# Optimization experiments

Measured on AMD Instinct MI355X. Metric: run time of the kernel, lower is better.

Reference implementation:

```python
import jax
import jax.numpy as jnp
from jax import lax
import numpy as np

D_MODEL = 1024
BATCH = 2
SEQ = 8192
DEPTH = 1

MEM_LEN = 256
ROPE_THETA = 500000.0
LN_EPS = 1e-5
ALPHA = (2.0 * DEPTH) ** 0.25
BETA = (8.0 * DEPTH) ** -0.25
GMLP_WIDTH = D_MODEL
GMLP_GROUPS = 8
GMLP_CHUNK = 128
NSA_HEADS = 16
NSA_HEAD_DIM = D_MODEL // NSA_HEADS
NSA_KV_HEADS = 4
NSA_GROUP = NSA_HEADS // NSA_KV_HEADS
NSA_KV_DIM = NSA_KV_HEADS * NSA_HEAD_DIM
ROT_DIM = NSA_HEAD_DIM // 4
CMP_BLOCK = 32
CMP_STRIDE = 16
CMP_HIDDEN = 4 * NSA_HEAD_DIM
SLC_BLOCK = 64
N_SELECT = 16
WINDOW = 512
Q_BLOCK = 128
XATTN_HEADS = 4
XATTN_HEAD_DIM = D_MODEL // XATTN_HEADS
D_FF = 4 * D_MODEL
IN_SIZES = (GMLP_WIDTH, GMLP_WIDTH, NSA_HEADS * NSA_HEAD_DIM, 6 * NSA_KV_DIM, 3 * NSA_HEADS, D_MODEL, D_MODEL)
IN_COLS = sum(IN_SIZES)


def layer_norm(x, g, b):
    xf = x.astype(jnp.float32)
    mu = jnp.mean(xf, axis=-1, keepdims=True)
    var = jnp.mean(jnp.square(xf - mu), axis=-1, keepdims=True)
    y = (xf - mu) * lax.rsqrt(var + LN_EPS) * g.astype(jnp.float32) + b.astype(jnp.float32)
    return y.astype(x.dtype)


def masked_softmax(s, mask):
    s = jnp.where(mask, s.astype(jnp.float32), -1e30)
    p = jax.nn.softmax(s, axis=-1)
    return jnp.where(mask, p, 0.0)


def partial_rope(x, pos):
    half = ROT_DIM // 2
    inv = ROPE_THETA ** (-jnp.arange(half, dtype=jnp.float32) / half)
    ang = pos.astype(jnp.float32)[..., None] * inv
    cos = jnp.cos(ang)[:, :, None, :]
    sin = jnp.sin(ang)[:, :, None, :]
    xf = x.astype(jnp.float32)
    x1, x2, rest = xf[..., :half], xf[..., half:ROT_DIM], xf[..., ROT_DIM:]
    out = jnp.concatenate([x1 * cos - x2 * sin, x2 * cos + x1 * sin, rest], axis=-1)
    return out.astype(x.dtype)


def gmlp_spatial_gating(u, v, ln_g, ln_b, w_s, b_s):
    B, S, C = v.shape
    v = layer_norm(v, ln_g, ln_b)
    vg = v.reshape(B, S // GMLP_CHUNK, GMLP_CHUNK, GMLP_GROUPS, C // GMLP_GROUPS)
    w = jnp.tril(w_s)
    mixed = jnp.einsum('gts,bnsgc->bntgc', w, vg) + b_s.T[None, None, :, :, None]
    return u * mixed.reshape(B, S, C)


def compress_blocks(k, pe, w1, b1, w2, b2):
    B, S = k.shape[:2]
    n_cmp = (S - CMP_BLOCK) // CMP_STRIDE + 1
    idx = CMP_STRIDE * np.arange(n_cmp)[:, None] + np.arange(CMP_BLOCK)[None, :]
    blocks = k[:, idx] + pe[None, None, :, None, :]
    flat = blocks.transpose(0, 1, 3, 2, 4).reshape(B, n_cmp, NSA_KV_HEADS, CMP_BLOCK * NSA_HEAD_DIM)
    h = jax.nn.gelu(flat @ w1 + b1)
    return h @ w2 + b2


def nsa_attention(q, k_cmp, v_cmp, k_slc, v_slc, k_win, v_win, g_nsa, positions,
                  cmp_k_pe, cmp_k_w1, cmp_k_b1, cmp_k_w2, cmp_k_b2,
                  cmp_v_pe, cmp_v_w1, cmp_v_b1, cmp_v_w2, cmp_v_b2):
    B, S = q.shape[:2]
    dt = q.dtype
    n_cmp = (S - CMP_BLOCK) // CMP_STRIDE + 1
    n_slc = S // SLC_BLOCK
    n_sel = min(N_SELECT, n_slc)
    n_qb = S // Q_BLOCK
    scale = NSA_HEAD_DIM ** -0.5

    q = partial_rope(q, positions).reshape(B, S, NSA_KV_HEADS, NSA_GROUP, NSA_HEAD_DIM)
    k_slc = partial_rope(k_slc, positions)
    k_win = partial_rope(k_win, positions)
    cmp_start = CMP_STRIDE * np.arange(n_cmp)
    cmp_end = cmp_start + CMP_BLOCK - 1
    kc = partial_rope(compress_blocks(k_cmp, cmp_k_pe, cmp_k_w1, cmp_k_b1, cmp_k_w2, cmp_k_b2), positions[:, cmp_end])
    vc = compress_blocks(v_cmp, cmp_v_pe, cmp_v_w1, cmp_v_b1, cmp_v_w2, cmp_v_b2)

    slc_start = SLC_BLOCK * np.arange(n_slc)
    overlap = jnp.asarray(((cmp_start[:, None] <= slc_start[None, :] + SLC_BLOCK - 1)
                           & (cmp_end[:, None] >= slc_start[None, :])).astype(np.float32))

    ks_blocks = k_slc.reshape(B, n_slc, SLC_BLOCK, NSA_KV_HEADS, NSA_HEAD_DIM).transpose(0, 3, 1, 2, 4)
    vs_blocks = v_slc.reshape(B, n_slc, SLC_BLOCK, NSA_KV_HEADS, NSA_HEAD_DIM).transpose(0, 3, 1, 2, 4)
    pad = ((0, 0), (WINDOW, 0), (0, 0), (0, 0))
    kw_pad = jnp.pad(k_win, pad)
    vw_pad = jnp.pad(v_win, pad)
    gates = jax.nn.sigmoid(g_nsa.astype(jnp.float32)).astype(dt).reshape(B, S, NSA_KV_HEADS, NSA_GROUP, 3)
    b_ix = jnp.arange(B)[:, None, None, None]
    h_ix = jnp.arange(NSA_KV_HEADS)[None, :, None, None]
    cmp_end_j = jnp.asarray(cmp_end)
    blk = jnp.arange(n_slc)
    m_sel = n_sel * SLC_BLOCK

    def query_block(qb):
        q0 = qb * Q_BLOCK
        t = q0 + jnp.arange(Q_BLOCK)
        qblk = lax.dynamic_slice_in_dim(q, q0, Q_BLOCK, axis=1)
        gblk = lax.dynamic_slice_in_dim(gates, q0, Q_BLOCK, axis=1)
        s_c = jnp.einsum('bqhgd,bnhd->bhgqn', qblk, kc) * scale
        p_c = masked_softmax(s_c, cmp_end_j[None, :] <= t[:, None])
        o_c = jnp.einsum('bhgqn,bnhd->bqhgd', p_c.astype(dt), vc)
        p_slc = jnp.einsum('bhgqn,nj->bhqj', p_c, overlap)
        cur = t // SLC_BLOCK
        valid = blk[None, :] <= cur[:, None]
        forced = (blk[None, :] == 0) | (blk[None, :] == cur[:, None]) | (blk[None, :] == cur[:, None] - 1)
        score = jnp.where(forced, jnp.inf, jnp.where(valid, p_slc, -jnp.inf))
        _, sel = lax.top_k(score, n_sel)
        k_sel = ks_blocks[b_ix, h_ix, sel].reshape(B, NSA_KV_HEADS, Q_BLOCK, m_sel, NSA_HEAD_DIM)
        v_sel = vs_blocks[b_ix, h_ix, sel].reshape(B, NSA_KV_HEADS, Q_BLOCK, m_sel, NSA_HEAD_DIM)
        kpos = (sel[..., None] * SLC_BLOCK + jnp.arange(SLC_BLOCK)).reshape(B, NSA_KV_HEADS, 1, Q_BLOCK, m_sel)
        s_s = jnp.einsum('bqhgd,bhqmd->bhgqm', qblk, k_sel) * scale
        p_s = masked_softmax(s_s, kpos <= t[:, None])
        o_s = jnp.einsum('bhgqm,bhqmd->bqhgd', p_s.astype(dt), v_sel)
        kw = lax.dynamic_slice_in_dim(kw_pad, q0, Q_BLOCK + WINDOW, axis=1)
        vw = lax.dynamic_slice_in_dim(vw_pad, q0, Q_BLOCK + WINDOW, axis=1)
        kpos_w = q0 - WINDOW + jnp.arange(Q_BLOCK + WINDOW)
        diff = t[:, None] - kpos_w[None, :]
        mask_w = (diff >= 0) & (diff < WINDOW) & (kpos_w[None, :] >= 0)
        s_w = jnp.einsum('bqhgd,bkhd->bhgqk', qblk, kw) * scale
        p_w = masked_softmax(s_w, mask_w)
        o_w = jnp.einsum('bhgqk,bkhd->bqhgd', p_w.astype(dt), vw)
        return gblk[..., 0:1] * o_c + gblk[..., 1:2] * o_s + gblk[..., 2:3] * o_w

    o = lax.map(query_block, jnp.arange(n_qb))
    return o.transpose(1, 0, 2, 3, 4, 5).reshape(B, S, NSA_HEADS * NSA_HEAD_DIM)


def memory_cross_attention(h, mem, w_q, w_kv, w_o):
    B, S, _ = h.shape
    M = mem.shape[1]
    q = (h @ w_q).reshape(B, S, XATTN_HEADS, XATTN_HEAD_DIM)
    k, v = jnp.split(mem @ w_kv, 2, axis=-1)
    k = k.reshape(B, M, XATTN_HEADS, XATTN_HEAD_DIM)
    v = v.reshape(B, M, XATTN_HEADS, XATTN_HEAD_DIM)
    s = jnp.einsum('bshd,bmhd->bhsm', q, k).astype(jnp.float32) * (XATTN_HEAD_DIM ** -0.5)
    p = jax.nn.softmax(s, axis=-1).astype(h.dtype)
    o = jnp.einsum('bhsm,bmhd->bshd', p, v).reshape(B, S, D_MODEL)
    return o @ w_o


def setup_inputs(seed: int = 0) -> dict:
    key = jax.random.key(seed)
    ks = iter(jax.random.split(key, 48))
    L = DEPTH

    def nrm(shape, scale):
        return scale * jax.random.normal(next(ks), shape, jnp.float32)

    def gain(shape):
        return 1.0 + nrm(shape, 0.02)

    fl = CMP_BLOCK * NSA_HEAD_DIM
    return {
        'x': nrm((BATCH, SEQ, D_MODEL), 1.0),
        'mem': nrm((BATCH, MEM_LEN, D_MODEL), 1.0),
        'positions': jnp.broadcast_to(jnp.arange(SEQ, dtype=jnp.int32), (BATCH, SEQ)),
        'ln_in_g': gain((D_MODEL,)),
        'ln_in_b': nrm((D_MODEL,), 0.02),
        'w_in': nrm((L, D_MODEL, IN_COLS), D_MODEL ** -0.5),
        'gmlp_ln_g': gain((L, GMLP_WIDTH)),
        'gmlp_ln_b': nrm((L, GMLP_WIDTH), 0.02),
        'gmlp_ws': nrm((L, GMLP_GROUPS, GMLP_CHUNK, GMLP_CHUNK), GMLP_CHUNK ** -0.5),
        'gmlp_bs': gain((L, GMLP_GROUPS, GMLP_CHUNK)),
        'cmp_k_pe': nrm((L, CMP_BLOCK, NSA_HEAD_DIM), 0.02),
        'cmp_k_w1': nrm((L, fl, CMP_HIDDEN), fl ** -0.5),
        'cmp_k_b1': nrm((L, CMP_HIDDEN), 0.02),
        'cmp_k_w2': nrm((L, CMP_HIDDEN, NSA_HEAD_DIM), CMP_HIDDEN ** -0.5),
        'cmp_k_b2': nrm((L, NSA_HEAD_DIM), 0.02),
        'cmp_v_pe': nrm((L, CMP_BLOCK, NSA_HEAD_DIM), 0.02),
        'cmp_v_w1': nrm((L, fl, CMP_HIDDEN), fl ** -0.5),
        'cmp_v_b1': nrm((L, CMP_HIDDEN), 0.02),
        'cmp_v_w2': nrm((L, CMP_HIDDEN, NSA_HEAD_DIM), CMP_HIDDEN ** -0.5),
        'cmp_v_b2': nrm((L, NSA_HEAD_DIM), 0.02),
        'w_out': nrm((L, D_MODEL, D_MODEL), BETA * D_MODEL ** -0.5),
        'ln1_g': gain((L, D_MODEL)),
        'ln1_b': nrm((L, D_MODEL), 0.02),
        'w_xq': nrm((L, D_MODEL, D_MODEL), D_MODEL ** -0.5),
        'w_xkv': nrm((L, D_MODEL, 2 * D_MODEL), D_MODEL ** -0.5),
        'w_xo': nrm((L, D_MODEL, D_MODEL), BETA * D_MODEL ** -0.5),
        'ln2_g': gain((L, D_MODEL)),
        'ln2_b': nrm((L, D_MODEL), 0.02),
        'w_ff1': nrm((L, D_MODEL, D_FF), D_MODEL ** -0.5),
        'w_ff2': nrm((L, D_FF, D_MODEL), BETA * D_FF ** -0.5),
        'ln3_g': gain((L, D_MODEL)),
        'ln3_b': nrm((L, D_MODEL), 0.02),
    }


def reference(x, mem, positions, ln_in_g, ln_in_b, w_in, gmlp_ln_g, gmlp_ln_b, gmlp_ws, gmlp_bs,
              cmp_k_pe, cmp_k_w1, cmp_k_b1, cmp_k_w2, cmp_k_b2,
              cmp_v_pe, cmp_v_w1, cmp_v_b1, cmp_v_w2, cmp_v_b2,
              w_out, ln1_g, ln1_b, w_xq, w_xkv, w_xo, ln2_g, ln2_b, w_ff1, w_ff2, ln3_g, ln3_b):
    B, S, _ = x.shape
    split_idx = [int(c) for c in np.cumsum(IN_SIZES)[:-1]]
    h = layer_norm(x, ln_in_g, ln_in_b)
    for l in range(DEPTH):
        z = h @ w_in[l]
        u, v, q, kv, g_nsa, g_a, g_b = jnp.split(z, split_idx, axis=-1)
        y_a = gmlp_spatial_gating(jax.nn.gelu(u), jax.nn.gelu(v), gmlp_ln_g[l], gmlp_ln_b[l], gmlp_ws[l], gmlp_bs[l])
        k_cmp, v_cmp, k_slc, v_slc, k_win, v_win = [
            t.reshape(B, S, NSA_KV_HEADS, NSA_HEAD_DIM) for t in jnp.split(kv, 6, axis=-1)]
# ... rest of the reference not shown
```

## Files before the change

kernel.hip:

```cpp
#include <hip/hip_runtime.h>
#include <hip/hip_cooperative_groups.h>
#include <cstdio>
#include <cstdint>
namespace cg = cooperative_groups;

#define LAS __attribute__((address_space(3)))
typedef unsigned short bf16_t;
typedef short bf16x8 __attribute__((ext_vector_type(8)));
typedef float f32x4 __attribute__((ext_vector_type(4)));
typedef float f32x2 __attribute__((ext_vector_type(2)));
typedef unsigned u32x4 __attribute__((ext_vector_type(4)));
typedef unsigned u32x2 __attribute__((ext_vector_type(2)));

__device__ __forceinline__ unsigned f2bf(float f) { unsigned u = __builtin_bit_cast(unsigned, f); return (u + 0x7fffu + ((u >> 16) & 1u)) >> 16; }
__device__ __forceinline__ unsigned pk2(float lo, float hi) { return f2bf(lo) | (f2bf(hi) << 16); }
__device__ __forceinline__ float bflo(unsigned w) { return __builtin_bit_cast(float, w << 16); }
__device__ __forceinline__ float bfhi(unsigned w) { return __builtin_bit_cast(float, w & 0xffff0000u); }
__device__ __forceinline__ float bf1(bf16_t h) { return __builtin_bit_cast(float, ((unsigned)h) << 16); }
__device__ __forceinline__ float gelu_t(float x) { const float u = x * (1.f + 0.044715f * x * x); const float e = __builtin_amdgcn_exp2f(-2.3022081986f * u); return x * __builtin_amdgcn_rcpf(1.f + e); }
__device__ __forceinline__ float sigm(float x) { return __builtin_amdgcn_rcpf(1.f + __builtin_amdgcn_exp2f(-1.4426950409f * x)); }
__device__ __forceinline__ float wave_sum(float v) {
#pragma unroll
    for (int o = 1; o < 64; o <<= 1) v += __shfl_xor(v, o);
    return v;
// ... 71 lines not shown
        voffA[i] = (unsigned)(R * lda + C) * 2u; voffB[i] = (unsigned)(Rb * K + C) * 2u; }
    const size_t kstep = (size_t)(BK * 2);
    const size_t hstepA = (size_t)HALF * lda * 2, hstepB = (size_t)HALF * K * 2;
    const size_t tstepA = 2 * hstepA, tstepB = 2 * hstepB;
    const unsigned ldsw = (unsigned)wid * 1024u;
    const int aoff = lds_byte(wr * 64 + fr, fq * 8), boff = lds_byte(wc * 32 + fr, fq * 8);
#define PG8_SA(b, h) (((b) * 2 + (h)) * HTB)
#define PG8_SB(b, h) ((4 + (b) * 2 + (h)) * HTB)
#define PG8_STAGE(bufoff, gbase, voff) do { _Pragma("unroll") for (int _i = 0; _i < 2; ++_i) \
        __builtin_amdgcn_global_load_lds((const unsigned*)((const char*)(gbase) + (voff)[_i]), (LAS unsigned*)(lds + (bufoff) + ldsw + _i * 8192), 16, 0, 0); } while (0)
#define PG8_LDA(dst, b, h) do { _Pragma("unroll") for (int m = 0; m < 4; ++m) _Pragma("unroll") for (int k = 0; k < 2; ++k) dst[m][k] = *(const LAS bf16x8*)(lds + PG8_SA(b, h) + aoff + m * 2048 + k * 1024); } while (0)
#define PG8_LDB(dst, b, h) do { _Pragma("unroll") for (int n = 0; n < 2; ++n) _Pragma("unroll") for (int k = 0; k < 2; ++k) dst[n][k] = *(const LAS bf16x8*)(lds + PG8_SB(b, h) + boff + n * 2048 + k * 1024); } while (0)
#define PG8_MMA(ai, bj, At, Bt) do { __builtin_amdgcn_s_setprio(1); _Pragma("unroll") for (int m = 0; m < 4; ++m) _Pragma("unroll") for (int n = 0; n < 2; ++n) _Pragma("unroll") for (int k = 0; k < 2; ++k) \
        acc[ai][bj][m][n] = __builtin_amdgcn_mfma_f32_16x16x32_bf16(Bt[n][k], At[m][k], acc[ai][bj][m][n], 0, 0, 0); __builtin_amdgcn_s_setprio(0); } while (0)
#define PG8_WAIT_V(n) asm volatile("s_waitcnt vmcnt(" #n ")" ::: "memory")
#define PG8_WAIT_L(n) asm volatile("s_waitcnt lgkmcnt(" #n ")" ::: "memory")
#define PG8_BAR __builtin_amdgcn_s_barrier()
#define PG8_SCHED __builtin_amdgcn_sched_barrier(0)
    Unit cur, nxt; int ui = 0;
    if (!S.next(0, cur)) return;
    f32x4 acc[2][2][4][2];
#pragma unroll
    for (int a = 0; a < 2; ++a)
#pragma unroll
        for (int b = 0; b < 2; ++b)
#pragma unroll
            for (int m = 0; m < 4; ++m)
#pragma unroll
                for (int n = 0; n < 2; ++n) acc[a][b][m][n] = (f32x4){0.f, 0.f, 0.f, 0.f};
    bf16x8 At[4][2], B0[2][2], B1[2][2];
    const char* cA = (const char*)g.A + (size_t)cur.pm * tstepA; const char* cB = (const char*)g.Bt + (size_t)cur.pn * tstepB;
    PG8_STAGE(PG8_SB(0, 0), cB, voffB); PG8_STAGE(PG8_SB(0, 1), cB + hstepB, voffB); PG8_STAGE(PG8_SA(0, 0), cA, voffA); PG8_STAGE(PG8_SA(0, 1), cA + hstepA, voffA);
    if (wr == 1) PG8_BAR;
    PG8_WAIT_V(2); PG8_BAR;
    PG8_STAGE(PG8_SB(1, 0), cB + kstep, voffB); PG8_STAGE(PG8_SA(1, 0), cA + kstep, voffA); PG8_STAGE(PG8_SB(1, 1), cB + hstepB + kstep, voffB);
    PG8_WAIT_V(6); PG8_BAR;
    for (;;) {
        const bool has_next = S.next(ui + 1, nxt);
        const char* nA = has_next ? (const char*)g.A + (size_t)nxt.pm * tstepA : cA; const char* nB = has_next ? (const char*)g.Bt + (size_t)nxt.pn * tstepB : cB;
        for (int t = 0; t < nt; t += 2) {
            const bool last = (t == nt - 2);
            const char* a1 = cA + (size_t)(t + 1) * kstep;
            const char* a2 = last ? nA : cA + (size_t)(t + 2) * kstep; const char* b2 = last ? nB : cB + (size_t)(t + 2) * kstep;
            const char* a3 = a2 + kstep; const char* b3 = b2 + kstep;
            PG8_LDB(B0, 0, 0); PG8_LDB(B1, 0, 1); PG8_SCHED; PG8_LDA(At, 0, 0); PG8_STAGE(PG8_SA(1, 1), a1 + hstepA, voffA);
            PG8_WAIT_V(8); PG8_WAIT_L(0); PG8_BAR; PG8_MMA(0, 0, At, B0); PG8_MMA(0, 1, At, B1); PG8_BAR; PG8_SCHED;
            PG8_LDA(At, 0, 1); PG8_STAGE(PG8_SB(0, 0), b2, voffB); PG8_STAGE(PG8_SB(0, 1), b2 + hstepB, voffB); PG8_STAGE(PG8_SA(0, 0), a2, voffA);
            PG8_WAIT_V(8); PG8_WAIT_L(0); PG8_BAR; PG8_MMA(1, 0, At, B0); PG8_MMA(1, 1, At, B1); PG8_BAR; PG8_SCHED;
            PG8_LDB(B0, 1, 0); PG8_LDB(B1, 1, 1); PG8_SCHED; PG8_LDA(At, 1, 0); PG8_STAGE(PG8_SA(0, 1), a2 + hstepA, voffA);
            PG8_WAIT_V(8); PG8_WAIT_L(0); PG8_BAR; PG8_MMA(0, 0, At, B0); PG8_MMA(0, 1, At, B1); PG8_BAR; PG8_SCHED;
            PG8_LDA(At, 1, 1); PG8_STAGE(PG8_SB(1, 0), b3, voffB); PG8_STAGE(PG8_SB(1, 1), b3 + hstepB, voffB); PG8_STAGE(PG8_SA(1, 0), a3, voffA);
            PG8_WAIT_V(8); PG8_WAIT_L(0); PG8_BAR; PG8_MMA(1, 0, At, B0); PG8_MMA(1, 1, At, B1); PG8_BAR; PG8_SCHED;
        }
        if constexpr (ALIGN_EPI) { if (wr == 0) PG8_BAR; }
        E(acc, cur, wr, wc, fr, fq);
        if (!has_next) break;
#pragma unroll
        for (int a = 0; a < 2; ++a)
#pragma unroll
            for (int b = 0; b < 2; ++b)
#pragma unroll
                for (int m = 0; m < 4; ++m)
#pragma unroll
                    for (int n = 0; n < 2; ++n) acc[a][b][m][n] = (f32x4){0.f, 0.f, 0.f, 0.f};
        cur = nxt; cA = nA; cB = nB; ++ui;
        if constexpr (ALIGN_EPI) { if (wr == 1) PG8_BAR; }
    }
    PG8_WAIT_V(0);
    if constexpr (!ALIGN_EPI) { if (wr == 0) PG8_BAR; }
    PG8_BAR;
#undef PG8_SA
#undef PG8_SB
#undef PG8_STAGE
#undef PG8_LDA
#undef PG8_LDB
#undef PG8_MMA
#undef PG8_WAIT_V
#undef PG8_WAIT_L
#undef PG8_BAR
#undef PG8_SCHED
}
}

constexpr int NB = 2, S = 8192, D = 1024, T = NB * S, FF = 4096;
constexpr int ZC = 6912;
constexpr int C_U = 0, C_V = 1024, C_Q = 2048, C_KCMP = 3072, C_VCMP = 3328, C_KSLC = 3584, C_VSLC = 3840, C_KWIN = 4096, C_VWIN = 4352, C_GN = 4608, C_GA = 4656, C_GB = 5680;
constexpr float ALPHA = 1.189207115002721f;
constexpr float QSCALE = 0.125f * 1.4426950408889634f;
constexpr float XSCALE = 0.0625f * 1.4426950408889634f;
constexpr float LN_EPS = 1e-5f;
constexpr size_t MiB = 1u << 20;
constexpr size_t WS_Z = 0, WS_KCMPT = 216 * MiB, WS_VCMPT = 224 * MiB, WS_VSLCT = 232 * MiB, WS_VWINT = 240 * MiB, WS_HDNK = 248 * MiB, WS_HDNV = 250 * MiB,
                 WS_KC = 252 * MiB, WS_VCT = 252 * MiB + 512 * 1024, WS_WOUT_T = 253 * MiB, WS_C1 = 255 * MiB, WS_W2KT = 255 * MiB + 4096, WS_W2VT = 255 * MiB + 65536, WS_WSTRIL = 255 * MiB + 131072, WS_C1P = 255 * MiB + 524288;
constexpr size_t WS_HF = 0, WS_HB = 64 * MiB, WS_XQ = 96 * MiB, WS_XO = 128 * MiB, WS_ACCF = 160 * MiB, WS_FFB = 96 * MiB,
                 WS_WXQ_T = 224 * MiB, WS_WXO_T = 226 * MiB, WS_WFF1_T = 228 * MiB, WS_WFF2_T = 236 * MiB;
constexpr size_t DO_H0B = 0, DO_MIX = 0, DO_WIN_T = 32 * MiB, DO_WXKV_T = 46 * MiB, DO_MEMB = 50 * MiB, DO_XKV = 51 * MiB, DO_XVT = 53 * MiB, DO_ROPE = 54 * MiB, DO_W1KT = 55 * MiB, DO_W1VT = 56 * MiB;
constexpr int LDS_BYTES = 147456;

struct Args { const float* in[32]; float* out; unsigned char* ws; int ph_lo, ph_hi; };

__device__ __forceinline__ void tr_item(const float* W, int K, int N, int Npad, bf16_t* WT, LAS float* scr, int item, int lane) {
    const int nblk = Npad / 32, kb = item / nblk, nb = item % nblk, k0 = 64 * kb, n0 = 32 * nb;
    const int cc = n0 + (lane & 31);
#pragma unroll 8
    for (int i = 0; i < 32; ++i) { const int kk = 2 * i + (lane >> 5); scr[kk * 33 + (lane & 31)] = (cc < N) ? W[(size_t)(k0 + kk) * N + cc] : 0.f; }
    LDS_WAIT();
    const int c = lane & 7;
#pragma unroll
    for (int j = 0; j < 4; ++j) { const int n = (lane >> 3) + 8 * j; const LAS float* s = scr + (8 * c) * 33 + n;
        u32x4 o; o.x = pk2(s[0 * 33], s[1 * 33]); o.y = pk2(s[2 * 33], s[3 * 33]); o.z = pk2(s[4 * 33], s[5 * 33]); o.w = pk2(s[6 * 33], s[7 * 33]);
        *(u32x4*)(WT + (size_t)(n0 + n) * K + k0 + 8 * c) = o; }
    LDS_WAIT();
}

__device__ __forceinline__ void ln_apply(f32x4 (&v)[4], const float* g, const float* b, int lane) {
    float s = 0.f;
#pragma unroll
    for (int j = 0; j < 4; ++j) s += (v[j].x + v[j].y) + (v[j].z + v[j].w);
    const float mean = wave_sum(s) * (1.f / 1024.f); float s2 = 0.f;
#pragma unroll
    for (int j = 0; j < 4; ++j) { v[j] = v[j] - mean; s2 += (v[j].x * v[j].x + v[j].y * v[j].y) + (v[j].z * v[j].z + v[j].w * v[j].w); }
    const float rstd = 1.f / sqrtf(wave_sum(s2) * (1.f / 1024.f) + LN_EPS);
#pragma unroll
    for (int j = 0; j < 4; ++j) { const f32x4 gg = *(const f32x4*)(g + 4 * lane + 256 * j), bb = *(const f32x4*)(b + 4 * lane + 256 * j); v[j] = v[j] * rstd * gg + bb; }
}
__device__ __forceinline__ void row_load(f32x4 (&v)[4], const float* p, int lane) {
#pragma unroll
    for (int j = 0; j < 4; ++j) v[j] = *(const f32x4*)(p + 4 * lane + 256 * j);
}
__device__ __forceinline__ void row_store_f32(const f32x4 (&v)[4], float* p, int lane) {
#pragma unroll
    for (int j = 0; j < 4; ++j) *(f32x4*)(p + 4 * lane + 256 * j) = v[j];
}
__device__ __forceinline__ void row_store_bf16(const f32x4 (&v)[4], bf16_t* p, int lane) {
#pragma unroll
    for (int j = 0; j < 4; ++j) { u32x2 w; w.x = pk2(v[j].x, v[j].y); w.y = pk2(v[j].z, v[j].w); *(u32x2*)(p + 4 * lane + 256 * j) = w; }
}

#define MFMA16(a, b, c) __builtin_amdgcn_mfma_f32_16x16x32_bf16((a), (b), (c), 0, 0, 0)

__device__ __forceinline__ void qk32(const bf16_t* kp, size_t t1off, bf16x8 qf0, bf16x8 qf1, f32x4& s0, f32x4& s1) {
    const bf16x8 k00 = *(const bf16x8*)(kp), k01 = *(const bf16x8*)(kp + 32), k10 = *(const bf16x8*)(kp + t1off), k11 = *(const bf16x8*)(kp + t1off + 32);
    const f32x4 z = {0.f, 0.f, 0.f, 0.f};
    s0 = MFMA16(k00, qf0, z); s0 = MFMA16(k01, qf1, s0); s1 = MFMA16(k10, qf0, z); s1 = MFMA16(k11, qf1, s1);
}
__device__ __forceinline__ void pv32(const bf16_t* vp, size_t dtoff, bf16x8 pb, f32x4 (&o)[4]) {
#pragma unroll
    for (int dt = 0; dt < 4; ++dt) { const u32x2 lo = *(const u32x2*)(vp + dt * dtoff), hi = *(const u32x2*)(vp + dt * dtoff + 16);
        u32x4 w; w.x = lo.x; w.y = lo.y; w.z = hi.x; w.w = hi.y; o[dt] = MFMA16(__builtin_bit_cast(bf16x8, w), pb, o[dt]); }
}
__device__ __forceinline__ unsigned cvtpk(float lo, float hi) { unsigned r; asm volatile("v_cvt_pk_bf16_f32 %0, %1, %2" : "=v"(r) : "v"(lo), "v"(hi)); return r; }
__device__ __forceinline__ bf16x8 pack_p(const float (&p)[8]) { u32x4 w; w.x = cvtpk(p[0], p[1]); w.y = cvtpk(p[2], p[3]); w.z = cvtpk(p[4], p[5]); w.w = cvtpk(p[6], p[7]); return __builtin_bit_cast(bf16x8, w); }
__device__ __forceinline__ float dpp_xor1(float v) { return __builtin_bit_cast(float, __builtin_amdgcn_mov_dpp(__builtin_bit_cast(int, v), 0xB1, 0xF, 0xF, true)); }
__device__ __forceinline__ float dpp_xor2(float v) { return __builtin_bit_cast(float, __builtin_amdgcn_mov_dpp(__builtin_bit_cast(int, v), 0x4E, 0xF, 0xF, true)); }
__device__ __forceinline__ bf16x8 osm_step(f32x4 s0, f32x4 s1, unsigned vm, float& m, float& l, f32x4 (&o)[4]) {
    const float NINF = -__builtin_inff();
#pragma unroll
    for (int e = 0; e < 4; ++e) { s0[e] = ((vm >> e) & 1u) ? s0[e] : NINF; s1[e] = ((vm >> (4 + e)) & 1u) ? s1[e] : NINF; }
    float mx = fmaxf(fmaxf(fmaxf(s0[0], s0[1]), fmaxf(s0[2], s0[3])), fmaxf(fmaxf(s1[0], s1[1]), fmaxf(s1[2], s1[3])));
    if (__ballot(mx > m + 8.f) != 0ull) {
        float r = fmaxf(mx, __shfl_xor(mx, 16)); r = fmaxf(r, __shfl_xor(r, 32));
        const float mn = fmaxf(m, r), alpha = __builtin_amdgcn_exp2f(m - mn); m = mn; l *= alpha;
#pragma unroll
        for (int dt = 0; dt < 4; ++dt) o[dt] = o[dt] * alpha;
    }
    float p[8];
#pragma unroll
    for (int e = 0; e < 4; ++e) { p[e] = __builtin_amdgcn_exp2f(s0[e] - m); p[4 + e] = __builtin_amdgcn_exp2f(s1[e] - m); }
    l += ((p[0] + p[1]) + (p[2] + p[3])) + ((p[4] + p[5]) + (p[6] + p[7]));
    return pack_p(p);
}

__device__ __forceinline__ void osm_step64(f32x4 (&s)[4], unsigned vm, float& m, float& l, f32x4 (&o)[4], bf16x8& pb0, bf16x8& pb1) {
    const float NINF = -__builtin_inff();
#pragma unroll
    for (int qd = 0; qd < 4; ++qd)
#pragma unroll
        for (int e = 0; e < 4; ++e) s[qd][e] = ((vm >> (4 * qd + e)) & 1u) ? s[qd][e] : NINF;
    const float mx = fmaxf(fmaxf(fmaxf(fmaxf(s[0][0], s[0][1]), fmaxf(s[0][2], s[0][3])), fmaxf(fmaxf(s[1][0], s[1][1]), fmaxf(s[1][2], s[1][3]))),
                           fmaxf(fmaxf(fmaxf(s[2][0], s[2][1]), fmaxf(s[2][2], s[2][3])), fmaxf(fmaxf(s[3][0], s[3][1]), fmaxf(s[3][2], s[3][3]))));
    if (__ballot(mx > m + 8.f) != 0ull) {
        float r = fmaxf(mx, __shfl_xor(mx, 16)); r = fmaxf(r, __shfl_xor(r, 32));
        const float mn = fmaxf(m, r), alpha = __builtin_amdgcn_exp2f(m - mn); m = mn; l *= alpha;
#pragma unroll
        for (int dt = 0; dt < 4; ++dt) o[dt] = o[dt] * alpha;
    }
    float p[8], q[8];
#pragma unroll
    for (int e = 0; e < 4; ++e) { p[e] = __builtin_amdgcn_exp2f(s[0][e] - m); p[4 + e] = __builtin_amdgcn_exp2f(s[1][e] - m); q[e] = __builtin_amdgcn_exp2f(s[2][e] - m); q[4 + e] = __builtin_amdgcn_exp2f(s[3][e] - m); }
    l += (((p[0] + p[1]) + (p[2] + p[3])) + ((p[4] + p[5]) + (p[6] + p[7]))) + (((q[0] + q[1]) + (q[2] + q[3])) + ((q[4] + q[5]) + (q[6] + q[7])));
    pb0 = pack_p(p); pb1 = pack_p(q);
}

__global__ void __launch_bounds__(512, 2) mk_fwd(Args a) {
    extern __shared__ __attribute__((aligned(16))) unsigned char lds_raw[];
    LAS unsigned char* lds = (LAS unsigned char*)lds_raw;
    cg::grid_group grid = cg::this_grid();
    const int tid = threadIdx.x, lane = tid & 63, wid = __builtin_amdgcn_readfirstlane(tid >> 6);
    const int G = gridDim.x, gw = blockIdx.x * 8 + wid, NGW = G * 8, gtid = blockIdx.x * 512 + tid, NGT = G * 512;
    unsigned char* ws = a.ws; unsigned char* dout = (unsigned char*)a.out;
    const int lo = a.ph_lo, hi = a.ph_hi;
#define IN(k) (lo <= (k) && (k) < hi)
#define SYNC(k) do { if (IN(k) && IN((k) + 1)) grid.sync(); } while (0)
#ifndef PROBE_PH
#define PROBE_PH -1
#endif
#ifndef PROBE_N
#define PROBE_N 2
#endif
#ifndef PROBE_MASK
#define PROBE_MASK 0
#endif
#define PRB(k) ((k) == PROBE_PH || ((PROBE_MASK >> (k)) & 1))
#define RPT(k) for (int rp_ = 0; rp_ < (PRB(k) ? PROBE_N : 1); ++rp_, (PRB(k) && rp_ < PROBE_N) ? grid.sync() : (void)0)
    bf16_t* const Z = (bf16_t*)(ws + WS_Z);
    float* const ROPE = (float*)(dout + DO_ROPE);

    if (IN(0)) RPT(0) {
        LAS float* scr = (LAS float*)(lds + wid * 8448);
        constexpr int I_WIN = 16 * 216, I_XKV = 16 * 64, I_W1 = 32 * 8, I_W2 = 4 * 2, I_WOUT = 16 * 32;
        constexpr int NIT = I_WIN + I_XKV + 2 * I_W1 + 2 * I_W2 + I_WOUT;
        for (int it = gw; it < NIT; it += NGW) { int r = it;
            if (r < I_WIN) { tr_item(a.in[5], 1024, 6704, 6912, (bf16_t*)(dout + DO_WIN_T), scr, r, lane); continue; } r -= I_WIN;
            if (r < I_XKV) { tr_item(a.in[24], 1024, 2048, 2048, (bf16_t*)(dout + DO_WXKV_T), scr, r, lane); continue; } r -= I_XKV;
            if (r < I_W1) { tr_item(a.in[11], 2048, 256, 256, (bf16_t*)(dout + DO_W1KT), scr, r, lane); continue; } r -= I_W1;
            if (r < I_W1) { tr_item(a.in[16], 2048, 256, 256, (bf16_t*)(dout + DO_W1VT), scr, r, lane); continue; } r -= I_W1;
            if (r < I_W2) { tr_item(a.in[13], 256, 64, 64, (bf16_t*)(ws + WS_W2KT), scr, r, lane); continue; } r -= I_W2;
            if (r < I_W2) { tr_item(a.in[18], 256, 64, 64, (bf16_t*)(ws + WS_W2VT), scr, r, lane); continue; } r -= I_W2;
            tr_item(a.in[20], 1024, 1024, 1024, (bf16_t*)(ws + WS_WOUT_T), scr, r, lane);
        }
        for (int m = gw; m < T; m += NGW) { f32x4 v[4]; row_load(v, a.in[0] + (size_t)m * D, lane); ln_apply(v, a.in[3], a.in[4], lane); row_store_bf16(v, (bf16_t*)(dout + DO_H0B) + (size_t)m * D, lane); }
        for (int i = gtid; i < 512 * 1024 / 4; i += NGT) { const f32x4 v = *(const f32x4*)(a.in[1] + 4 * (size_t)i); u32x2 w; w.x = pk2(v.x, v.y); w.y = pk2(v.z, v.w); *(u32x2*)((bf16_t*)(dout + DO_MEMB) + 4 * (size_t)i) = w; }
        for (int i = gtid; i < T * 8; i += NGT) { const int tok = i >> 3, fi = i & 7; const int pos = ((const int*)a.in[2])[tok];
            float inv = 1.0f;
            inv = fi == 1 ? 0.19392274474868576f : inv; inv = fi == 2 ? 0.03760603093086393f : inv; inv = fi == 3 ? 0.007292664737217109f : inv; inv = fi == 4 ? 0.001414213562373095f : inv;
            inv = fi == 5 ? 0.0002742481756762073f : inv; inv = fi == 6 ? 5.318295896944988e-05f : inv; inv = fi == 7 ? 1.031338537721246e-05f : inv;
            const float ang = (float)pos * inv; ROPE[tok * 16 + fi] = cosf(ang); ROPE[tok * 16 + 8 + fi] = sinf(ang); }
        for (int i = gtid; i < 8 * 128 * 128; i += NGT) { const int t = (i >> 7) & 127, s = i & 127; const float w = a.in[8][i]; ((bf16_t*)(ws + WS_WSTRIL))[i] = (bf16_t)(s <= t ? f2bf(w) : 0u); }
        for (int job = blockIdx.x; job < 64; job += G) if (tid < 256) { const int mat = job >> 5, ks = job & 31; const float* pe = a.in[mat ? 15 : 10] + ks * 64; const float* w1 = a.in[mat ? 16 : 11] + (size_t)ks * 64 * 256 + tid; float sum = 0.f;
#pragma unroll 16
            for (int k = 0; k < 64; ++k) sum += pe[k] * w1[(size_t)k * 256];
            ((float*)(ws + WS_C1P))[job * 256 + tid] = sum; }
    }
    SYNC(0);

    if (IN(1)) RPT(1) {
        { pg8::Gemm g{(const bf16_t*)(dout + DO_H0B), (const bf16_t*)(dout + DO_WIN_T), T, ZC, D, D}; pg8::StaticOrder So; So.init(T, ZC, G, (int)blockIdx.x);
          pg8::EpiBf16<0> E{Z, ZC, nullptr, 1.f}; pg8::gemm_phase<pg8::EpiBf16<0>, pg8::StaticOrder, true>(lds, g, So, E); }
        { pg8::Gemm g{(const bf16_t*)(dout + DO_MEMB), (const bf16_t*)(dout + DO_WXKV_T), 512, 2048, D, D}; pg8::StaticOrder So; So.init(512, 2048, G, (G - 1) - (int)blockIdx.x);
          pg8::EpiBf16<0> E{(bf16_t*)(dout + DO_XKV), 2048, nullptr, 1.f}; pg8::gemm_phase<pg8::EpiBf16<0>, pg8::StaticOrder, true>(lds, g, So, E); }
    }
    SYNC(1);

    if (IN(2)) RPT(2) {
        bf16_t* const KCMPT = (bf16_t*)(ws + WS_KCMPT); bf16_t* const VCMPT = (bf16_t*)(ws + WS_VCMPT);
        for (int tok = gw; tok < T; tok += NGW) {
            bf16_t* zr = Z + (size_t)tok * ZC; const int b = tok >> 13, t = tok & 8191;
            float rc[8], rs[8];
            { const f32x4 c0 = *(const f32x4*)(ROPE + tok * 16), c1 = *(const f32x4*)(ROPE + tok * 16 + 4), s0 = *(const f32x4*)(ROPE + tok * 16 + 8), s1 = *(const f32x4*)(ROPE + tok * 16 + 12);
#pragma unroll
              for (int e = 0; e < 4; ++e) { rc[e] = c0[e]; rc[4 + e] = c1[e]; rs[e] = s0[e]; rs[4 + e] = s1[e]; } }
            { const u32x4 w0 = *(const u32x4*)(zr + C_V + 16 * lane), w1 = *(const u32x4*)(zr + C_V + 16 * lane + 8); float f[16];
#pragma unroll
              for (int e = 0; e < 4; ++e) { f[2 * e] = bflo(w0[e]); f[2 * e + 1] = bfhi(w0[e]); f[8 + 2 * e] = bflo(w1[e]); f[8 + 2 * e + 1] = bfhi(w1[e]); }
              float s = 0.f;
#pragma unroll
              for (int e = 0; e < 16; ++e) { f[e] = gelu_t(f[e]); s += f[e]; }
              const float mean = wave_sum(s) * (1.f / 1024.f); float s2 = 0.f;
#pragma unroll
              for (int e = 0; e < 16; ++e) { f[e] -= mean; s2 += f[e] * f[e]; }
              const float rstd = 1.f / sqrtf(wave_sum(s2) * (1.f / 1024.f) + LN_EPS);
              const float* gg = a.in[6] + 16 * lane; const float* bb = a.in[7] + 16 * lane; u32x4 o0, o1;
#pragma unroll
              for (int e = 0; e < 4; ++e) { o0[e] = pk2(f[2 * e] * rstd * gg[2 * e] + bb[2 * e], f[2 * e + 1] * rstd * gg[2 * e + 1] + bb[2 * e + 1]);
                                            o1[e] = pk2(f[8 + 2 * e] * rstd * gg[8 + 2 * e] + bb[8 + 2 * e], f[9 + 2 * e] * rstd * gg[9 + 2 * e] + bb[9 + 2 * e]); }
              *(u32x4*)(zr + C_V + 16 * lane) = o0; *(u32x4*)(zr + C_V + 16 * lane + 8) = o1; }
            { const u32x4 w0 = *(const u32x4*)(zr + C_Q + 16 * lane), w1 = *(const u32x4*)(zr + C_Q + 16 * lane + 8); float f[16];
#pragma unroll
              for (int e = 0; e < 4; ++e) { f[2 * e] = bflo(w0[e]); f[2 * e + 1] = bfhi(w0[e]); f[8 + 2 * e] = bflo(w1[e]); f[8 + 2 * e + 1] = bfhi(w1[e]); }
              if ((lane & 3) == 0) {
#pragma unroll
                  for (int i = 0; i < 8; ++i) { const float x1 = f[i], x2 = f[8 + i]; f[i] = x1 * rc[i] - x2 * rs[i]; f[8 + i] = x2 * rc[i] + x1 * rs[i]; } }
              u32x4 o0, o1;
#pragma unroll
              for (int e = 0; e < 4; ++e) { o0[e] = pk2(f[2 * e] * QSCALE, f[2 * e + 1] * QSCALE); o1[e] = pk2(f[8 + 2 * e] * QSCALE, f[9 + 2 * e] * QSCALE); }
              *(u32x4*)(zr + C_Q + 16 * lane) = o0; *(u32x4*)(zr + C_Q + 16 * lane + 8) = o1; }
            { const int h = lane >> 4, r = lane & 15; const size_t bh = (size_t)(b * 4 + h);
              const f32x4 rcl = *(const f32x4*)(ROPE + tok * 16 + 4 * (r & 1)), rsl = *(const f32x4*)(ROPE + tok * 16 + 8 + 4 * (r & 1));
#pragma unroll
              for (int sg = 0; sg < 6; ++sg) {
                  const u32x2 w = *(const u32x2*)(zr + C_KCMP + sg * 256 + 4 * lane);
                  if (sg == 0) *(u32x2*)(KCMPT + (bh * 8192 + t) * 64 + 4 * r) = w;
                  else if (sg == 1) *(u32x2*)(VCMPT + (bh * 8192 + t) * 64 + 4 * r) = w;
                  else if (sg == 2 || sg == 4) {
                      float x[4] = {bflo(w.x), bfhi(w.x), bflo(w.y), bfhi(w.y)}; float y[4];
#pragma unroll
                      for (int e = 0; e < 4; ++e) { const float other = __shfl_xor(x[e], 2); const float c = rcl[e], sn = rsl[e];
                          y[e] = (r < 2) ? (x[e] * c - other * sn) : ((r < 4) ? (x[e] * c + other * sn) : x[e]); }
// ... 341 lines not shown
                for (int ks = 0; ks < 8; ++ks) acc = MFMA16(*(const bf16x8*)(kp + 32 * ks), qf[ks], acc);
                s[kt] = acc; }
            float mx = -1e30f;
#pragma unroll
            for (int kt = 0; kt < 16; ++kt) mx = fmaxf(fmaxf(mx, fmaxf(s[kt][0], s[kt][1])), fmaxf(s[kt][2], s[kt][3]));
            mx = fmaxf(mx, __shfl_xor(mx, 16)); mx = fmaxf(mx, __shfl_xor(mx, 32));
            float l = 0.f; bf16x8 pf[8];
#pragma unroll
            for (int kk = 0; kk < 8; ++kk) { float p[8];
#pragma unroll
                for (int e = 0; e < 4; ++e) { p[e] = __builtin_amdgcn_exp2f(s[2 * kk][e] - mx); p[4 + e] = __builtin_amdgcn_exp2f(s[2 * kk + 1][e] - mx); l += p[e] + p[4 + e]; }
                pf[kk] = pack_p(p); }
            l += __shfl_xor(l, 16); l += __shfl_xor(l, 32); const float invl = 1.f / l;
            f32x4 o[16];
#pragma unroll
            for (int dt = 0; dt < 16; ++dt) o[dt] = (f32x4){0.f, 0.f, 0.f, 0.f};
#pragma unroll
            for (int vb = 0; vb < 4; ++vb) {
                if (vb != 1) WAITV(0);
                __builtin_amdgcn_s_barrier(); asm volatile("" ::: "memory");
                if (vb == 1) X_ISSUE(6);
                if (vb == 2) X_ISSUE(7);
                X_VGRP(vb & 1, 0, pf[2 * vb], pf[2 * vb + 1]); X_VGRP(vb & 1, 4, pf[2 * vb], pf[2 * vb + 1]); X_VGRP(vb & 1, 8, pf[2 * vb], pf[2 * vb + 1]); X_VGRP(vb & 1, 12, pf[2 * vb], pf[2 * vb + 1]); }
#pragma unroll
            for (int dt = 0; dt < 16; ++dt) { u32x2 ow; ow.x = cvtpk(o[dt][0] * invl, o[dt][1] * invl); ow.y = cvtpk(o[dt][2] * invl, o[dt][3] * invl);
                *(u32x2*)(XO + (size_t)(tok0 + j) * 1024 + hx * 256 + 16 * dt + 4 * q4) = ow; }
        }
        WAITV(0); __syncthreads();
#undef WAITV
#undef X_ISSUE
#undef X_WAIT
#undef MK8
#undef X_VGRP
    }
    SYNC(9);

    if (IN(10)) RPT(10) { pg8::Gemm g{(const bf16_t*)(ws + WS_XO), (const bf16_t*)(ws + WS_WXO_T), T, D, D, D}; pg8::StaticOrder So; So.init(T, D, G, (int)blockIdx.x);
        pg8::EpiF32 E{(float*)(ws + WS_ACCF), D}; pg8::gemm_phase<pg8::EpiF32, pg8::StaticOrder, true>(lds, g, So, E); }
    SYNC(10);

    if (IN(11)) RPT(11) {
        for (int m = gw; m < T; m += NGW) { f32x4 v[4], ac[4]; row_load(v, (const float*)(ws + WS_HF) + (size_t)m * D, lane); row_load(ac, (const float*)(ws + WS_ACCF) + (size_t)m * D, lane);
#pragma unroll
            for (int jx = 0; jx < 4; ++jx) v[jx] = v[jx] * ALPHA + ac[jx];
            ln_apply(v, a.in[26], a.in[27], lane); row_store_f32(v, (float*)(ws + WS_HF) + (size_t)m * D, lane); row_store_bf16(v, (bf16_t*)(ws + WS_HB) + (size_t)m * D, lane); }
    }
    SYNC(11);

    if (IN(12)) RPT(12) { pg8::Gemm g{(const bf16_t*)(ws + WS_HB), (const bf16_t*)(ws + WS_WFF1_T), T, FF, D, D}; pg8::StaticOrder So; So.init(T, FF, G, (int)blockIdx.x);
        pg8::EpiBf16<3> E{(bf16_t*)(ws + WS_FFB), FF, nullptr, 1.f}; pg8::gemm_phase<pg8::EpiBf16<3>, pg8::StaticOrder, true>(lds, g, So, E); }
    SYNC(12);

    if (IN(13)) RPT(13) { pg8::Gemm g{(const bf16_t*)(ws + WS_FFB), (const bf16_t*)(ws + WS_WFF2_T), T, D, FF, FF}; pg8::StaticOrder So; So.init(T, D, G, (int)blockIdx.x);
        pg8::EpiF32 E{a.out, D}; pg8::gemm_phase<pg8::EpiF32, pg8::StaticOrder, true>(lds, g, So, E); }
    SYNC(13);

    if (IN(14)) RPT(14) {
        for (int m = gw; m < T; m += NGW) { f32x4 v[4], ac[4]; row_load(v, (const float*)(ws + WS_HF) + (size_t)m * D, lane); row_load(ac, a.out + (size_t)m * D, lane);
#pragma unroll
            for (int jx = 0; jx < 4; ++jx) v[jx] = v[jx] * ALPHA + ac[jx];
            ln_apply(v, a.in[30], a.in[31], lane); row_store_f32(v, a.out + (size_t)m * D, lane); }
    }
#undef IN
#undef SYNC
}

constexpr int NPHASE = 15;
extern "C" void kernel_launch(void* const* d_in, const int* in_sizes, int n_in, void* d_out, int out_size, void* d_ws, size_t ws_size, hipStream_t stream) {
    static int grid = 0;
    if (grid == 0) {
        if (n_in != 32 || out_size != T * D || ws_size < 256 * MiB) { fprintf(stderr, "kernel_launch: unexpected shapes (n_in %d out %d ws %zu)\n", n_in, out_size, ws_size); grid = -1; return; }
        int dev = 0, cus = 0, per_cu = 0;
        hipGetDevice(&dev); hipDeviceGetAttribute(&cus, hipDeviceAttributeMultiprocessorCount, dev);
        hipFuncSetAttribute((const void*)mk_fwd, hipFuncAttributeMaxDynamicSharedMemorySize, LDS_BYTES);
        hipOccupancyMaxActiveBlocksPerMultiprocessor(&per_cu, (const void*)mk_fwd, 512, LDS_BYTES);
        (void)hipGetLastError();
        if (per_cu < 1) fprintf(stderr, "kernel_launch: occupancy query says %d blocks per CU\n", per_cu);
        grid = cus > 0 ? cus : 256;
    }
    if (grid < 0) return;
    Args a{};
    for (int i = 0; i < 32; ++i) a.in[i] = (const float*)d_in[i];
    a.out = (float*)d_out; a.ws = (unsigned char*)d_ws; a.ph_lo = 0; a.ph_hi = NPHASE;
    void* args[] = {&a};
    hipError_t e = hipLaunchCooperativeKernel((const void*)mk_fwd, dim3(grid), dim3(512), args, LDS_BYTES, stream);
    if (e != hipSuccess) fprintf(stderr, "cooperative launch failed: %s (grid %d)\n", hipGetErrorString(e), grid);
}
```

Baseline: 2.165 ms.

## Replace cooperative grid.sync with hierarchical per-XCD atomic barrier

Adds a two-level grid barrier: blocks first arrive on a per-XCD counter, then one block per XCD arrives on a top-level counter, and the others spin on a per-XCD generation word. All phase syncs except the first now use it, which is meant to cut cross-die atomic traffic and the latency of cooperative grid.sync. It adds a memset of the barrier region before each launch, spin loops with timeouts, and LDS slots that cache the per-XCD block count. Correctness relies on the release and acquire fences and on the counts being right.

New measurement: 1.918 ms. -11.4%, faster.

```diff
diff --git a/kernel.hip b/kernel.hip
--- a/kernel.hip
+++ b/kernel.hip
@@ -177,6 +177,75 @@
 }
 }
 
+#define XB_TMO      128
+#define XB_XCNT(j)  (256  + 64 * (j))
+#define XB_XSUB(j)  (1280 + 64 * (j))
+#define XB_XGEN(j)  (2304 + 64 * (j))
+#define XB_TOP      3328
+#define XB_TOPGEN   3392
+#define XCD_BAR_WORDS 3456
+#define XB_SPIN_CAP (1u << 18)
+
+__device__ __forceinline__ unsigned xb_ld(unsigned* p)              { return __hip_atomic_load(p, __ATOMIC_RELAXED, __HIP_MEMORY_SCOPE_AGENT); }
+__device__ __forceinline__ unsigned xb_add(unsigned* p, unsigned v) { return __hip_atomic_fetch_add(p, v, __ATOMIC_RELAXED, __HIP_MEMORY_SCOPE_AGENT); }
+__device__ __forceinline__ unsigned xb_xcc_id() { return (unsigned)__builtin_amdgcn_s_getreg((3 << 11) | 20) & 0xFu; }
+#define XB_SPIN(cond, bar) do { unsigned _sp = 0; while (cond) { __builtin_amdgcn_s_sleep(1); \
+    if ((++_sp & 255u) == 0u) { if (xb_ld(&(bar)[XB_TMO])) break; if (_sp > XB_SPIN_CAP) { atomicAdd(&(bar)[XB_TMO], 1u); break; } } } } while (0)
+
+struct XcdBarrier {
+    unsigned* bar; unsigned x;
+    volatile LAS unsigned* st;
+};
+
+__device__ __forceinline__ XcdBarrier xcd_barrier_post(unsigned* bar, volatile LAS unsigned* st) {
+    XcdBarrier b; b.bar = bar; b.x = xb_xcc_id(); b.st = st;
+    if (threadIdx.x == 0) (void)xb_add(&bar[XB_XCNT(b.x)], 1u);
+    return b;
+}
+__device__ __forceinline__ void xcd_barrier_complete(unsigned* bar, unsigned x, unsigned& nloc, unsigned& nx) {
+    const unsigned G = gridDim.x * gridDim.y * gridDim.z;
+    unsigned sum, cnt, mine, sp = 0u;
+    for (;;) {
+        sum = 0u; cnt = 0u; mine = 0u;
+#pragma unroll
+        for (unsigned j = 0; j < 16; ++j) { const unsigned c = xb_ld(&bar[XB_XCNT(j)]); sum += c; cnt += (c > 0u) ? 1u : 0u; mine = (j == x) ? c : mine; }
+        if (sum == G) break;
+        __builtin_amdgcn_s_sleep(1);
+        if ((++sp & 255u) == 0u) { if (xb_ld(&bar[XB_TMO])) break; if (sp > XB_SPIN_CAP) { atomicAdd(&bar[XB_TMO], 1u); break; } }
+    }
+    nloc = mine > 0u ? mine : 1u; nx = cnt > 0u ? cnt : 1u;
+}
+
+__device__ __forceinline__ void xcd_barrier(const XcdBarrier& b) {
+    asm volatile("s_waitcnt vmcnt(0)" ::: "memory");
+    __syncthreads();
+    if (threadIdx.x == 0) {
+        unsigned* bar = b.bar;
+        __builtin_amdgcn_s_waitcnt(0);
+        unsigned nloc = b.st[0], nx = b.st[1];
+        if (nloc == 0u) { xcd_barrier_complete(bar, b.x, nloc, nx); b.st[0] = nloc; b.st[1] = nx; }
+        const unsigned old = xb_add(&bar[XB_XSUB(b.x)], 1u);
+        const unsigned gen = old / nloc;
+        if (old + 1u == (gen + 1u) * nloc) {
+            __builtin_amdgcn_fence(__ATOMIC_RELEASE, "agent");
+            asm volatile("s_waitcnt vmcnt(0)" ::: "memory");
+            const unsigned og = xb_add(&bar[XB_TOP], 1u);
+            const unsigned tg = og / nx;
+            if (og + 1u == (tg + 1u) * nx) xb_add(&bar[XB_TOPGEN], 1u);
+            else XB_SPIN(xb_ld(&bar[XB_TOPGEN]) == tg, bar);
+            __builtin_amdgcn_fence(__ATOMIC_ACQUIRE, "agent");
+            xb_add(&bar[XB_XGEN(b.x)], 1u);
+            asm volatile("s_waitcnt vmcnt(0)" ::: "memory");
+        } else {
+            XB_SPIN(xb_ld(&bar[XB_XGEN(b.x)]) == gen, bar);
+            __builtin_amdgcn_fence(__ATOMIC_ACQUIRE, "agent");
+            asm volatile("s_waitcnt vmcnt(0)" ::: "memory");
+        }
+    }
+    __syncthreads();
+}
+
+
 constexpr int NB = 2, S = 8192, D = 1024, T = NB * S, FF = 4096;
 constexpr int ZC = 6912;
 constexpr int C_U = 0, C_V = 1024, C_Q = 2048, C_KCMP = 3072, C_VCMP = 3328, C_KSLC = 3584, C_VSLC = 3840, C_KWIN = 4096, C_VWIN = 4352, C_GN = 4608, C_GA = 4656, C_GB = 5680;
@@ -186,7 +255,7 @@
 constexpr float LN_EPS = 1e-5f;
 constexpr size_t MiB = 1u << 20;
 constexpr size_t WS_Z = 0, WS_KCMPT = 216 * MiB, WS_VCMPT = 224 * MiB, WS_VSLCT = 232 * MiB, WS_VWINT = 240 * MiB, WS_HDNK = 248 * MiB, WS_HDNV = 250 * MiB,
-                 WS_KC = 252 * MiB, WS_VCT = 252 * MiB + 512 * 1024, WS_WOUT_T = 253 * MiB, WS_C1 = 255 * MiB, WS_W2KT = 255 * MiB + 4096, WS_W2VT = 255 * MiB + 65536, WS_WSTRIL = 255 * MiB + 131072, WS_C1P = 255 * MiB + 524288;
+                 WS_KC = 252 * MiB, WS_VCT = 252 * MiB + 512 * 1024, WS_WOUT_T = 253 * MiB, WS_C1 = 255 * MiB, WS_W2KT = 255 * MiB + 4096, WS_W2VT = 255 * MiB + 65536, WS_WSTRIL = 255 * MiB + 131072, WS_C1P = 255 * MiB + 524288, WS_BAR = 255 * MiB + 786432;
 constexpr size_t WS_HF = 0, WS_HB = 64 * MiB, WS_XQ = 96 * MiB, WS_XO = 128 * MiB, WS_ACCF = 160 * MiB, WS_FFB = 96 * MiB,
                  WS_WXQ_T = 224 * MiB, WS_WXO_T = 226 * MiB, WS_WFF1_T = 228 * MiB, WS_WFF2_T = 236 * MiB;
 constexpr size_t DO_H0B = 0, DO_MIX = 0, DO_WIN_T = 32 * MiB, DO_WXKV_T = 46 * MiB, DO_MEMB = 50 * MiB, DO_XKV = 51 * MiB, DO_XVT = 53 * MiB, DO_ROPE = 54 * MiB, DO_W1KT = 55 * MiB, DO_W1VT = 56 * MiB;
@@ -296,7 +365,7 @@
     unsigned char* ws = a.ws; unsigned char* dout = (unsigned char*)a.out;
     const int lo = a.ph_lo, hi = a.ph_hi;
 #define IN(k) (lo <= (k) && (k) < hi)
-#define SYNC(k) do { if (IN(k) && IN((k) + 1)) grid.sync(); } while (0)
+#define SYNC(k) do { if (IN(k) && IN((k) + 1)) { if ((k) == 0) grid.sync(); else xcd_barrier(xbar); } } while (0)
 #ifndef PROBE_PH
 #define PROBE_PH -1
 #endif
@@ -307,8 +376,12 @@
 #define PROBE_MASK 0
 #endif
 #define PRB(k) ((k) == PROBE_PH || ((PROBE_MASK >> (k)) & 1))
-#define RPT(k) for (int rp_ = 0; rp_ < (PRB(k) ? PROBE_N : 1); ++rp_, (PRB(k) && rp_ < PROBE_N) ? grid.sync() : (void)0)
+#define RPT(k) for (int rp_ = 0; rp_ < (PRB(k) ? PROBE_N : 1); ++rp_, (PRB(k) && rp_ < PROBE_N) ? xcd_barrier(xbar) : (void)0)
     bf16_t* const Z = (bf16_t*)(ws + WS_Z);
+    volatile LAS unsigned* xst = (volatile LAS unsigned*)(lds + LDS_BYTES - 64);
+    if (tid == 0) { xst[0] = 0u; xst[1] = 0u; }
+    __syncthreads();
+    const XcdBarrier xbar = xcd_barrier_post((unsigned*)(ws + WS_BAR), xst);
     float* const ROPE = (float*)(dout + DO_ROPE);
 
     if (IN(0)) RPT(0) {
@@ -816,6 +889,7 @@
     Args a{};
     for (int i = 0; i < 32; ++i) a.in[i] = (const float*)d_in[i];
     a.out = (float*)d_out; a.ws = (unsigned char*)d_ws; a.ph_lo = 0; a.ph_hi = NPHASE;
+    (void)hipMemsetAsync((char*)d_ws + WS_BAR, 0, 16384, stream);
     void* args[] = {&a};
     hipError_t e = hipLaunchCooperativeKernel((const void*)mk_fwd, dim3(grid), dim3(512), args, LDS_BYTES, stream);
     if (e != hipSuccess) fprintf(stderr, "cooperative launch failed: %s (grid %d)\n", hipGetErrorString(e), grid);
```
